# Optimization experiments

Hardware: AMD Instinct MI355X
Metric: run time of the kernel (lower is better)

Reference implementation:

```python
import jax
import jax.numpy as jnp
from jax import lax

D_MODEL = 1024
BATCH = 16
SEQ = 256
DEPTH = 4
DEC_BATCH = 2
DEC_SEQ = 1024
PAST_LEN = 256

GRID_W = 64
EPS = 1e-6
QBLOCK = 128
ROPE_BASE = 10000.0
H_A = 8
NOPE_DIM = 64
ROPE_DIM = 32
V_DIM = 64
QK_DIM = NOPE_DIM + ROPE_DIM
Q_RANK = 256
KV_RANK = 128
W_A = H_A * V_DIM
H_B = 4
DH_B = 128
W_B = H_B * DH_B
CHUNK = 64
W_C = 512
CONV_W = 3
H_D = 8
DH_D = 64
W_D = H_D * DH_D
WIN_R = 8
WIN_C = 16
EVEN_SPLITS = (Q_RANK, KV_RANK, ROPE_DIM, W_A, W_B, W_B, W_B, 2 * H_B, 2 * H_B, W_B, W_B)
EVEN_IN = Q_RANK + KV_RANK + ROPE_DIM + W_A + 5 * W_B + 4 * H_B
ODD_SPLITS = (W_C, W_C, W_C, W_C, W_D, W_D, W_D, W_D)
ODD_IN = 4 * W_C + 4 * W_D


def rms_norm(x, g):
    xf = x.astype(jnp.float32)
    y = xf * lax.rsqrt(jnp.mean(xf * xf, axis=-1, keepdims=True) + EPS)
    return (y * g.astype(jnp.float32)).astype(x.dtype)


def split_cols(u, sizes):
    out, start = [], 0
    for sz in sizes:
        out.append(u[..., start:start + sz])
        start += sz
    return out


def modulation(cond, w, b):
    mod = jax.nn.silu(cond) @ w + b
    shift, scale, gate = jnp.split(mod[:, None, :], 3, axis=-1)
    return shift, scale, gate


def _rotate_half(x, ang):
    cos = jnp.cos(ang)[None, :, None, :].astype(x.dtype)
    sin = jnp.sin(ang)[None, :, None, :].astype(x.dtype)
    x1, x2 = jnp.split(x, 2, axis=-1)
    return jnp.concatenate([x1 * cos - x2 * sin, x1 * sin + x2 * cos], axis=-1)


def axial_rope(x):
    n_tok = x.shape[1]
    t = jnp.arange(n_tok)
    row = (t // GRID_W).astype(jnp.float32)
    col = (t % GRID_W).astype(jnp.float32)
    nf = ROPE_DIM // 4
    inv = ROPE_BASE ** (-jnp.arange(nf, dtype=jnp.float32) / nf)
    xr, xc = jnp.split(x, 2, axis=-1)
    return jnp.concatenate([_rotate_half(xr, row[:, None] * inv), _rotate_half(xc, col[:, None] * inv)], axis=-1)


def rope_tail(x):
    return jnp.concatenate([x[..., :NOPE_DIM], axial_rope(x[..., NOPE_DIM:])], axis=-1)


def block_attention(q, k, v):
    b, sq, h, d = q.shape
    nb = sq // QBLOCK
    scale = d ** -0.5
    qb = jnp.moveaxis(q.reshape(b, nb, QBLOCK, h, d), 1, 0)

    def one_block(qblk):
        s = jnp.einsum('bqhd,bkhd->bhqk', qblk, k, preferred_element_type=jnp.float32) * scale
        p = jax.nn.softmax(s, axis=-1).astype(v.dtype)
        return jnp.einsum('bhqk,bkhd->bqhd', p, v)

    out = lax.map(one_block, qb)
    return jnp.moveaxis(out, 0, 1).reshape(b, sq, h, v.shape[-1])


def mla_keys_values(ckv, kpe, w_kv_b, k_norm):
    b, s, _ = ckv.shape
    kv = (ckv @ w_kv_b).reshape(b, s, H_A, NOPE_DIM + V_DIM)
    k_nope, v = kv[..., :NOPE_DIM], kv[..., NOPE_DIM:]
    k_pe = jnp.broadcast_to(kpe[:, :, None, :], (b, s, H_A, ROPE_DIM))
    k = rms_norm(jnp.concatenate([k_nope, k_pe], axis=-1), k_norm)
    return k, v


def mlstm_chunkwise(q, k, v, i_pre, f_pre, C0, n0, m0):
    b, s, h, d = q.shape
    nc = s // CHUNK

    def chunks(a):
        return jnp.moveaxis(a.reshape((b, nc, CHUNK) + a.shape[2:]), (1, 3), (0, 2))

    xs = (chunks(q), chunks(k * (d ** -0.5)), chunks(v), chunks(i_pre), chunks(jax.nn.log_sigmoid(f_pre)))
    tri = jnp.tril(jnp.ones((CHUNK, CHUNK), dtype=bool))

    def step(carry, inp):
        C, n, m = carry
        qc, kc, vc, ic, lf = inp
        cum = jnp.cumsum(lf, axis=-1)
        inter = cum + m[..., None]
        dmat = jnp.where(tri, cum[..., :, None] - cum[..., None, :] + ic[..., None, :], -jnp.inf)
        m_t = jnp.maximum(inter, jnp.max(dmat, axis=-1))
        w_inter = jnp.exp(inter - m_t)
        sc = jnp.einsum('bhtd,bhsd->bhts', qc, kc) * jnp.exp(dmat - m_t[..., None])
        num = w_inter[..., None] * jnp.einsum('bhtd,bhde->bhte', qc, C) + jnp.einsum('bhts,bhse->bhte', sc, vc)
        qn = w_inter * jnp.einsum('bhtd,bhd->bht', qc, n) + jnp.sum(sc, axis=-1)
        h_out = num / jnp.maximum(jnp.abs(qn), jnp.exp(-m_t))[..., None]
        cum_last = cum[..., -1]
        dec = cum_last[..., None] - cum + ic
        m_new = jnp.maximum(cum_last + m, jnp.max(dec, axis=-1))
        w_state = jnp.exp(cum_last + m - m_new)
        wk = jnp.exp(dec - m_new[..., None])
        C_new = w_state[..., None, None] * C + jnp.einsum('bhs,bhsd,bhse->bhde', wk, kc, vc)
        n_new = w_state[..., None] * n + jnp.einsum('bhs,bhsd->bhd', wk, kc)
        return (C_new, n_new, m_new), h_out

    final, hs = lax.scan(step, (C0, n0, m0), xs)
    h_seq = jnp.moveaxis(hs, (0, 2), (1, 3)).reshape(b, s, h, d)
    return final, h_seq


def mlstm_bidirectional(q, k, v, i_pre, f_pre, C0, n0, m0):
    dt = q.dtype
    q, k, v, i_pre, f_pre = (a.astype(jnp.float32) for a in (q, k, v, i_pre, f_pre))
    C0, n0, m0 = (a.astype(jnp.float32) for a in (C0, n0, m0))
    (Cf, nf, mf), h_f = mlstm_chunkwise(q, k, v, i_pre[:, :, 0], f_pre[:, :, 0], C0[:, 0], n0[:, 0], m0[:, 0])

    def flip(a):
        return jnp.flip(a, axis=1)

    (Cb, nb, mb), h_b = mlstm_chunkwise(flip(q), flip(k), flip(v), flip(i_pre[:, :, 1]), flip(f_pre[:, :, 1]),
                                        C0[:, 1], n0[:, 1], m0[:, 1])
    h = (h_f + flip(h_b)).astype(dt)
    return h, jnp.stack([Cf, Cb], axis=1), jnp.stack([nf, nb], axis=1), jnp.stack([mf, mb], axis=1)


def short_conv(u, w, bias):
    up = jnp.pad(u, ((0, 0), (1, 1), (0, 0)))
    return up[:, :-2] * w[0] + up[:, 1:-1] * w[1] + up[:, 2:] * w[2] + bias


def neighbourhood_attention(q, k, v, k_ctx, v_ctx, rpb):
    b, n, h, d = q.shape
    rows = n // GRID_W
    kr = min(WIN_R, rows)
    scale = d ** -0.5
    r = jnp.arange(rows)
    band = jnp.clip(r - kr // 2, 0, rows - kr)[:, None] + jnp.arange(kr)[None, :]
    col = jnp.arange(GRID_W)
    c0 = jnp.clip(col - WIN_C // 2, 0, GRID_W - WIN_C)
    col_ok = (col[None, :] >= c0[:, None]) & (col[None, :] < c0[:, None] + WIN_C)
    dr = band - r[:, None] + (WIN_R - 1)
    dc = jnp.clip(col[None, :] - col[:, None], -(WIN_C - 1), WIN_C - 1) + (WIN_C - 1)
    bias = rpb[:, dr[:, None, :, None], dc[None, :, None, :]].astype(jnp.float32)
    qg = q.reshape(b, rows, GRID_W, h, d)
    kg = k.reshape(b, rows, GRID_W, h, d)[:, band]
    vg = v.reshape(b, rows, GRID_W, h, d)[:, band].reshape(b, rows, kr * GRID_W, h, d)
    s_win = jnp.einsum('brqhd,brkwhd->bhrqkw', qg, kg, preferred_element_type=jnp.float32) * scale + bias[None]
    s_win = jnp.where(col_ok[None, None, None, :, None, :], s_win, -jnp.inf).reshape(b, h, rows, GRID_W, kr * GRID_W)
    s_ctx = jnp.einsum('brqhd,bkhd->bhrqk', qg, k_ctx, preferred_element_type=jnp.float32) * scale
    p = jax.nn.softmax(jnp.concatenate([s_win, s_ctx], axis=-1), axis=-1).astype(v.dtype)
    p_win, p_ctx = p[..., :kr * GRID_W], p[..., kr * GRID_W:]
    out = jnp.einsum('bhrqk,brkhd->brqhd', p_win, vg) + jnp.einsum('bhrqk,bkhd->brqhd', p_ctx, v_ctx)
    return out.reshape(b, n, h, d)


def even_mixer(h, lp, ctx=None):
    b, s, _ = h.shape
    qa, kva, kpe, g_a, q_m, k_m, v_m, i_m, f_m, o_m, g_m = split_cols(h @ lp['w_in'], EVEN_SPLITS)
    q = rms_norm((rms_norm(qa, lp['q_a_norm']) @ lp['w_q_b']).reshape(b, s, H_A, QK_DIM), lp['q_norm'])
    ckv = rms_norm(kva, lp['kv_a_norm'])
    k, v = mla_keys_values(ckv, kpe, lp['w_kv_b'], lp['k_norm'])
    i_pre = i_m.reshape(b, s, 2, H_B) + lp['b_i']
    f_pre = f_m.reshape(b, s, 2, H_B) + lp['b_f']
    if ctx is None:
        C0 = jnp.zeros((b, 2, H_B, DH_B, DH_B), jnp.float32)
        n0 = jnp.zeros((b, 2, H_B, DH_B), jnp.float32)
        m0 = jnp.zeros((b, 2, H_B), jnp.float32)
    else:
        ckv_c, kpe_c, C0, n0, m0 = ctx
        q, k = rope_tail(q), rope_tail(k)
        k_c, v_c = mla_keys_values(ckv_c, kpe_c, lp['w_kv_b'], lp['k_norm'])
        k = jnp.concatenate([k_c, k], axis=1)
        v = jnp.concatenate([v_c, v], axis=1)
    att = block_attention(q, k, v).reshape(b, s, W_A) * jax.nn.silu(g_a)
    hm, C_fin, n_fin, m_fin = mlstm_bidirectional(
        q_m.reshape(b, s, H_B, DH_B), k_m.reshape(b, s, H_B, DH_B), v_m.reshape(b, s, H_B, DH_B),
        i_pre, f_pre, C0, n0, m0)
    hm = rms_norm(hm, lp['h_norm'].reshape(H_B, DH_B)).reshape(b, s, W_B)
    hm = hm * jax.nn.sigmoid(o_m) * jax.nn.silu(g_m)
    out = jnp.concatenate([att, hm], axis=-1) @ lp['w_out']
    return out, (ckv, kpe, C_fin.astype(h.dtype), n_fin.astype(h.dtype), m_fin.astype(h.dtype))


def odd_mixer(h, lp, ctx=None):
    b, s, _ = h.shape
    xc, bc, cc, g_c, q_d, k_d, v_d, g_d = split_cols(h @ lp['w_in'], ODD_SPLITS)
    conv_out = bc * short_conv(cc * xc, lp['conv_w'], lp['conv_b']) * jax.nn.silu(g_c)
    q = rms_norm(q_d.reshape(b, s, H_D, DH_D), lp['q_norm'])
    k = rms_norm(k_d.reshape(b, s, H_D, DH_D), lp['k_norm'])
    v = v_d.reshape(b, s, H_D, DH_D)
    if ctx is None:
        na = block_attention(q, k, v)
    else:
        k_c, v_c = ctx
        na = neighbourhood_attention(q, k, v, k_c, v_c, lp['rpb'])
    na = na.reshape(b, s, W_D) * jax.nn.silu(g_d)
    out = jnp.concatenate([conv_out, na], axis=-1) @ lp['w_out']
    return out, (k, v)


def setup_inputs(seed: int = 0) -> dict:
    key = jax.random.key(seed)
    keys = jax.random.split(key, 48)
    ks = iter([keys[i] for i in range(48)])

    def nrm(shape, scale=1.0):
        return scale * jax.random.normal(next(ks), shape, jnp.float32)

    def gain(shape):
        return 1.0 + nrm(shape, 0.05)

    ne = (DEPTH + 1) // 2
    no = DEPTH // 2
    D = D_MODEL
    return {
        'x_prompt': nrm((BATCH, SEQ, D)),
        'x_sample': nrm((DEC_BATCH, DEC_SEQ, D)),
        'c': nrm((DEC_BATCH, D)),
        'cache_mla_ckv': nrm((DEC_BATCH, ne, PAST_LEN, KV_RANK)),
        'cache_mla_kpe': nrm((DEC_BATCH, ne, PAST_LEN, ROPE_DIM)),
        'state_mlstm_C': nrm((DEC_BATCH, ne, 2, H_B, DH_B, DH_B), 0.05),
        'state_mlstm_n': nrm((DEC_BATCH, ne, 2, H_B, DH_B), 0.05),
        'state_mlstm_m': 2.0 + nrm((DEC_BATCH, ne, 2, H_B), 0.5),
        'cache_na_k': nrm((DEC_BATCH, no, PAST_LEN, H_D, DH_D)),
        'cache_na_v': nrm((DEC_BATCH, no, PAST_LEN, H_D, DH_D)),
# ... rest of the reference not shown
```

## Files before the change

kernel.hip:

```cpp
#include <hip/hip_runtime.h>
#include <cstdio>
#include <cstdint>
#include <math.h>

#define GAS __attribute__((address_space(1)))
#define LAS __attribute__((address_space(3)))
typedef unsigned short bf16;
typedef unsigned v4u __attribute__((ext_vector_type(4)));
typedef unsigned v2u __attribute__((ext_vector_type(2)));
typedef float f32x4 __attribute__((ext_vector_type(4)));
typedef float f32x2 __attribute__((ext_vector_type(2)));
typedef float f32x16 __attribute__((ext_vector_type(16)));
typedef short bf16x8 __attribute__((ext_vector_type(8)));
typedef __bf16 bh8 __attribute__((ext_vector_type(8)));
typedef __bf16 bh2 __attribute__((ext_vector_type(2)));
typedef GAS unsigned gu32;
#define RLX_AGENT __ATOMIC_RELAXED, __HIP_MEMORY_SCOPE_AGENT
#define LDS_WAIT() asm volatile("s_waitcnt lgkmcnt(0)" ::: "memory")
#define VM_WAIT() asm volatile("s_waitcnt vmcnt(0)" ::: "memory")

constexpr int DM = 1024, NP = 4096, NS = 2048, NT = 6144;
constexpr int UE = 3584, UO = 4096;
constexpr float EPS = 1e-6f;
constexpr int CE_QA = 0, CE_KVA = 256, CE_GA = 384, CE_QM = 896, CE_KM = 1408, CE_VM = 1920, CE_OM = 2432, CE_GM = 2944, CE_KPE = 3456;
constexpr int CO_XC = 0, CO_BC = 512, CO_CC = 1024, CO_GC = 1536, CO_QD = 2048, CO_KD = 2560, CO_VD = 3072, CO_GD = 3584;
constexpr size_t O_Y = 0, O_CKV = 6291456, O_KPE = 7340032, O_C = 7602176, O_N = 11796480, O_M = 11829248, O_NK = 11829504, O_NV = 16023808;
constexpr size_t MiB = 1u << 20;
constexpr size_t WS_CTL = 0, CTL_ZERO_BYTES = 65536;
constexpr size_t WS_ROPE = 65536;
constexpr size_t WS_MOD = 131072;
constexpr size_t WS_AG = 327680;
constexpr size_t WS_WTEV = 1 * MiB;
constexpr size_t WS_WTOD = 17 * MiB;
constexpr size_t WS_WTOUT = 33 * MiB;
constexpr size_t WS_WTQB = 41 * MiB;
constexpr size_t WS_WTKVB = 42 * MiB;
constexpr size_t WS_NAKC = 43 * MiB;
constexpr size_t WS_NAVC = 44 * MiB;
constexpr size_t WS_C0T = 45 * MiB;
constexpr size_t WS_H = 47 * MiB;
constexpr size_t WS_U = 59 * MiB;
constexpr size_t WS_Z = 107 * MiB;
constexpr size_t WS_GATES = 119 * MiB;
constexpr size_t WS_Q = 120 * MiB;
constexpr size_t WS_KM = 129 * MiB;
constexpr size_t WS_VTM = 139 * MiB;
constexpr size_t WS_VTO = 146 * MiB;
constexpr size_t WS_LT = 152 * MiB;
constexpr size_t WS_NL = 200 * MiB;
constexpr int KROWS = 6656;

__device__ __forceinline__ unsigned pk2(float lo, float hi) { f32x2 v = {lo, hi}; bh2 b = __builtin_convertvector(v, bh2); return __builtin_bit_cast(unsigned, b); }
__device__ __forceinline__ float bf2f(unsigned u16) { return __builtin_bit_cast(float, u16 << 16); }
__device__ __forceinline__ float bflo(unsigned u) { return __builtin_bit_cast(float, u << 16); }
__device__ __forceinline__ float bfhi(unsigned u) { return __builtin_bit_cast(float, u & 0xffff0000u); }
__device__ __forceinline__ float silu_f(float x) { return x / (1.f + __expf(-x)); }
__device__ __forceinline__ float sigmoid_f(float x) { return 1.f / (1.f + __expf(-x)); }
__device__ __forceinline__ float logsigmoid_f(float x) { return fminf(x, 0.f) - log1pf(expf(-fabsf(x))); }
__device__ __forceinline__ int cond_of_row(int r) { return r < NP ? 0 : 1 + ((r - NP) >> 10); }
__device__ __forceinline__ float wave_sum(float v) {
#pragma unroll
    for (int o = 1; o < 64; o <<= 1) v += __shfl_xor(v, o);
    return v;
}
__device__ __forceinline__ float wave_max(float v) {
#pragma unroll
    for (int o = 1; o < 64; o <<= 1) v = fmaxf(v, __shfl_xor(v, o));
    return v;
}
__device__ __forceinline__ f32x16 mfma32(bh8 a, bh8 b, f32x16 c) { return __builtin_amdgcn_mfma_f32_32x32x16_bf16(a, b, c, 0, 0, 0); }
__device__ __forceinline__ bh8 ld16(const bf16* p) { return *(const bh8*)p; }
__device__ __forceinline__ bh8 ld2x8(const bf16* p0, const bf16* p1) { v2u a = *(const v2u*)p0, b = *(const v2u*)p1; v4u v = {a.x, a.y, b.x, b.y}; return __builtin_bit_cast(bh8, v); }
__device__ __forceinline__ bh8 pfrag(const f32x16& p, int s) {
    v4u v; v.x = pk2(p[8 * s + 0], p[8 * s + 1]); v.y = pk2(p[8 * s + 2], p[8 * s + 3]); v.z = pk2(p[8 * s + 4], p[8 * s + 5]); v.w = pk2(p[8 * s + 6], p[8 * s + 7]);
    return __builtin_bit_cast(bh8, v);
}
__device__ __forceinline__ int crow(int i, int hh) { return (i & 3) + 8 * (i >> 2) + 4 * hh; }
__device__ __forceinline__ void st4bf(bf16* p, float a, float b, float c, float d) { v2u v; v.x = pk2(a, b); v.y = pk2(c, d); *(v2u*)p = v; }

namespace pg8 {
#define PG8_LAS __attribute__((address_space(3)))
typedef unsigned short bf16_t;
// ... 804 lines not shown
    if (w < 2) { const int dir = w; const int row = R0 + lane;
        const float lf = logsigmoid_f(GT[(size_t)row * 16 + 8 + dir * 4 + h] + a.in[22][j * 8 + dir * 4 + h]);
        const float ii = GT[(size_t)row * 16 + dir * 4 + h] + a.in[21][j * 8 + dir * 4 + h];
        const float P = scan_incl_sum(lf, lane); const float T = __shfl(P, 63);
        const float dec = (dir == 0 ? (T - P) : (P - lf)) + ii;
        const float am = wave_max(dec);
        wgt[dir * 64 + lane] = expf(dec - am);
        if (lane == 0) { AG[((dir * 4 + h) * 96 + gc) * 2] = am; AG[((dir * 4 + h) * 96 + gc) * 2 + 1] = T; }
    }
    __syncthreads();
    stage_T(U + (size_t)R0 * UE + CE_KM + h * 128, UE, KwT, wgt, KwT + 128 * 72, wgt + 64, w, lane);
    stage_T(U + (size_t)R0 * UE + CE_VM + h * 128, UE, VT, nullptr, nullptr, nullptr, w, lane);
    __syncthreads();
    { const int dir = w >> 2, db = w & 3; const size_t ub = (size_t)((dir * 4 + h) * 96 + gc);
      bh8 bfr[4];
#pragma unroll
      for (int ks = 0; ks < 4; ++ks) bfr[ks] = ld16(KwT + dir * 128 * 72 + (32 * db + r) * 72 + 16 * ks + 8 * hh);
#pragma unroll
      for (int eb = 0; eb < 4; ++eb) { f32x16 acc;
#pragma unroll
          for (int i = 0; i < 16; ++i) acc[i] = 0.f;
#pragma unroll
          for (int ks = 0; ks < 4; ++ks) acc = mfma32(ld16(VT + (32 * eb + r) * 72 + 16 * ks + 8 * hh), bfr[ks], acc);
          float* dst = LT + ub * 16384 + 32 * db + r;
#pragma unroll
          for (int i = 0; i < 16; ++i) dst[(32 * eb + crow(i, hh)) * 128] = acc[i]; }
      if (tid < 256) { const int dr = tid >> 7, d = tid & 127; const bf16* p = KwT + dr * 128 * 72 + d * 72; float s = 0.f;
#pragma unroll 8
          for (int q = 0; q < 64; ++q) s += bf2f(p[q]);
          NL[(size_t)((dr * 4 + h) * 96 + gc) * 128 + d] = s; } }
    __syncthreads();
}

__device__ __forceinline__ void unit_mlstm_out(const Args& a, const Ctx& X, int j, int h, int gc) {
    const bf16* U = (const bf16*)(a.ws + WS_U); const float* GT = (const float*)(a.ws + WS_GATES);
    const float* AG = (const float*)(a.ws + WS_AG); const float* LT = (const float*)(a.ws + WS_LT); const float* NL = (const float*)(a.ws + WS_NL);
    const float* C0T = (const float*)(a.ws + WS_C0T);
    bf16* Z = (bf16*)(a.ws + WS_Z);
    unsigned char* L = X.ldsg;
    bf16* Qs = (bf16*)L; bf16* Ks = (bf16*)(L + 17408); bf16* VT = (bf16*)(L + 34816); bf16* CT = (bf16*)(L + 53248);
    float* ctm = (float*)(L + 88064); float* bb = ctm + 128; float* wint = bb + 128; float* emt = wint + 128;
    float* nprev = emt + 128;
    float* coef = nprev + 128;
    float* mprev = coef + 40;
    float* ssq = mprev + 8;
    const int tid = opaque_v(X.tid), lane = tid & 63, w = opaque_s(X.wave), r = lane & 31, hh = lane >> 5, R0 = gc * 64;
    int c, nc, gc0, initmat = -1, bs = 0;
    if (gc < 64) { c = gc & 3; nc = 4; gc0 = gc - c; }
    else { const int g2 = gc - 64; bs = g2 >> 4; c = g2 & 15; nc = 16; gc0 = 64 + 16 * bs; initmat = (bs * 2 + j) * 2 * 4; }
    if (tid == 0 || tid == 64) { const int dir = tid >> 6;
        const float* ag = AG + (size_t)((dir * 4 + h) * 96 + gc0) * 2;
        const float m0 = initmat >= 0 ? a.in[7][initmat + dir * 4 + h] : 0.f;
        float m = m0, sfx = 0.f;
        for (int q = 0; q < 20; ++q) coef[dir * 20 + q] = 0.f;
        if (dir == 0) { for (int i = 0; i < c; ++i) m = fmaxf(ag[2 * i + 1] + m, ag[2 * i]);
            for (int q = c - 1; q >= 0; --q) { coef[q] = expf(ag[2 * q] + sfx - m); sfx += ag[2 * q + 1]; } }
        else { for (int i = nc - 1; i > c; --i) m = fmaxf(ag[2 * i + 1] + m, ag[2 * i]);
            for (int q = c + 1; q < nc; ++q) { coef[20 + q] = expf(ag[2 * q] + sfx - m); sfx += ag[2 * q + 1]; } }
        coef[dir * 20 + 16] = initmat >= 0 ? expf(sfx + m0 - m) : 0.f;
        mprev[dir] = m; }
#pragma unroll
    for (int i = 0; i < 2; ++i) { const int q = tid + 512 * i, row = q >> 4, cc = q & 15;
        *(v4u*)(Qs + row * 136 + 8 * cc) = *(const v4u*)(U + (size_t)(R0 + row) * UE + CE_QM + h * 128 + 8 * cc);
        *(v4u*)(Ks + row * 136 + 8 * cc) = *(const v4u*)(U + (size_t)(R0 + row) * UE + CE_KM + h * 128 + 8 * cc); }
    stage_T(U + (size_t)R0 * UE + CE_VM + h * 128, UE, VT, nullptr, nullptr, nullptr, w, lane);
    __syncthreads();
    if (w < 2) { const int dir = w; const int row = R0 + lane;
        const float lf = logsigmoid_f(GT[(size_t)row * 16 + 8 + dir * 4 + h] + a.in[22][j * 8 + dir * 4 + h]);
        const float ii = GT[(size_t)row * 16 + dir * 4 + h] + a.in[21][j * 8 + dir * 4 + h];
        const float P = scan_incl_sum(lf, lane); const float T = __shfl(P, 63);
        const float cum = dir == 0 ? P : (T - P + lf);
        const float bv = ii - cum;
        const float pm = dir == 0 ? scan_incl_max(bv, lane) : scan_incl_max_rev(bv, lane);
        const float mp = mprev[dir];
        const float mt = cum + fmaxf(mp, pm);
        ctm[dir * 64 + lane] = cum - mt; bb[dir * 64 + lane] = bv; wint[dir * 64 + lane] = expf(cum + mp - mt); emt[dir * 64 + lane] = expf(-mt); }
    __syncthreads();
    const int tb = w & 1, eb = w >> 1, tau = 32 * tb + r;
    bh8 qf[8];
#pragma unroll
    for (int ks = 0; ks < 8; ++ks) qf[ks] = ld16(Qs + (32 * tb + r) * 136 + 16 * ks + 8 * hh);
    f32x16 hsum;
#pragma unroll
    for (int i = 0; i < 16; ++i) hsum[i] = 0.f;
#pragma unroll 1
    for (int dir = 0; dir < 2; ++dir) {
        { f32x4 acc[8];
#pragma unroll
          for (int i = 0; i < 8; ++i) acc[i] = (f32x4){0.f, 0.f, 0.f, 0.f};
          float nacc = 0.f;
          const int qlo = dir == 0 ? 0 : c + 1, qhi = dir == 0 ? c : nc;
#pragma unroll 1
          for (int q = qlo; q < qhi; ++q) { const float cf = coef[dir * 20 + q];
              const float* src = LT + (size_t)((dir * 4 + h) * 96 + gc0 + q) * 16384 + tid * 4;
#pragma unroll
              for (int i = 0; i < 8; ++i) acc[i] += cf * *(const f32x4*)(src + 2048 * i);
              if (tid < 128) nacc += cf * NL[(size_t)((dir * 4 + h) * 96 + gc0 + q) * 128 + tid]; }
          if (initmat >= 0) { const float cf = coef[dir * 20 + 16];
              const float* src = C0T + (size_t)(initmat + dir * 4 + h) * 16384 + tid * 4;
#pragma unroll
              for (int i = 0; i < 8; ++i) acc[i] += cf * *(const f32x4*)(src + 2048 * i);
              if (tid < 128) nacc += cf * a.in[6][(size_t)(initmat + dir * 4 + h) * 128 + tid]; }
#pragma unroll
          for (int i = 0; i < 8; ++i) { const int idx = tid * 4 + 2048 * i; st4bf(CT + (idx >> 7) * 136 + (idx & 127), acc[i].x, acc[i].y, acc[i].z, acc[i].w); }
          if (tid < 128) nprev[tid] = nacc; }
        __syncthreads();
        const float ct = ctm[dir * 64 + tau], wi = wint[dir * 64 + tau];
        f32x16 p[2]; float rs = 0.f;
#pragma unroll
        for (int sb = 0; sb < 2; ++sb) {
#pragma unroll
            for (int i = 0; i < 16; ++i) p[sb][i] = 0.f;
#pragma unroll
            for (int ks = 0; ks < 8; ++ks) p[sb] = mfma32(ld16(Ks + (32 * sb + r) * 136 + 16 * ks + 8 * hh), qf[ks], p[sb]);
#pragma unroll
            for (int g = 0; g < 4; ++g) { const f32x4 b4 = *(const f32x4*)(bb + dir * 64 + 32 * sb + 8 * g + 4 * hh);
#pragma unroll
                for (int e = 0; e < 4; ++e) { const int sg = 32 * sb + 8 * g + 4 * hh + e; const bool ok = dir == 0 ? (sg <= tau) : (sg >= tau);
                    const float v = ok ? p[sb][4 * g + e] * KSC * __expf(ct + b4[e]) : 0.f; p[sb][4 * g + e] = v; rs += v; } }
        }
        rs += __shfl_xor(rs, 32);
        float qd = 0.f;
#pragma unroll
        for (int ks = 0; ks < 8; ++ks) { const v4u qq = __builtin_bit_cast(v4u, qf[ks]); const float* np = nprev + 16 * ks + 8 * hh;
            qd += bflo(qq.x) * np[0] + bfhi(qq.x) * np[1] + bflo(qq.y) * np[2] + bfhi(qq.y) * np[3] + bflo(qq.z) * np[4] + bfhi(qq.z) * np[5] + bflo(qq.w) * np[6] + bfhi(qq.w) * np[7]; }
        qd += __shfl_xor(qd, 32);
        const float qn = wi * qd + rs;
        f32x16 acc;
#pragma unroll
        for (int i = 0; i < 16; ++i) acc[i] = 0.f;
#pragma unroll
        for (int ks = 0; ks < 8; ++ks) acc = mfma32(ld16(CT + (32 * eb + r) * 136 + 16 * ks + 8 * hh), qf[ks], acc);
#pragma unroll
        for (int i = 0; i < 16; ++i) acc[i] *= wi;
        const bf16* vp = VT + (32 * eb + r) * 72 + 4 * hh;
        acc = mfma32(ld2x8(vp, vp + 8), pfrag(p[0], 0), acc);
        acc = mfma32(ld2x8(vp + 16, vp + 24), pfrag(p[0], 1), acc);
        acc = mfma32(ld2x8(vp + 32, vp + 40), pfrag(p[1], 0), acc);
        acc = mfma32(ld2x8(vp + 48, vp + 56), pfrag(p[1], 1), acc);
        const float inv = 1.f / fmaxf(fabsf(qn), emt[dir * 64 + tau]);
#pragma unroll
        for (int i = 0; i < 16; ++i) hsum[i] += acc[i] * inv;
        __syncthreads();
    }
    { float ss = 0.f;
#pragma unroll
      for (int i = 0; i < 16; ++i) ss += hsum[i] * hsum[i];
      ss += __shfl_xor(ss, 32);
      if (hh == 0) ssq[(tb * 4 + eb) * 32 + r] = ss; }
    __syncthreads();
    { const float tot = ssq[(tb * 4 + 0) * 32 + r] + ssq[(tb * 4 + 1) * 32 + r] + ssq[(tb * 4 + 2) * 32 + r] + ssq[(tb * 4 + 3) * 32 + r];
      const float rstd = rsqrtf(tot * (1.f / 128.f) + EPS);
      const int row = R0 + tau; const float* hn = a.in[23] + j * 512 + h * 128;
#pragma unroll
      for (int g = 0; g < 4; ++g) { const int e0 = 32 * eb + 8 * g + 4 * hh;
          const f32x4 gn = *(const f32x4*)(hn + e0);
          const v2u om = *(const v2u*)(U + (size_t)row * UE + CE_OM + h * 128 + e0), gm = *(const v2u*)(U + (size_t)row * UE + CE_GM + h * 128 + e0);
          st4bf(Z + (size_t)row * DM + 512 + h * 128 + e0,
                hsum[4 * g] * rstd * gn.x * sigmoid_f(bflo(om.x)) * silu_f(bflo(gm.x)), hsum[4 * g + 1] * rstd * gn.y * sigmoid_f(bfhi(om.x)) * silu_f(bfhi(gm.x)),
                hsum[4 * g + 2] * rstd * gn.z * sigmoid_f(bflo(om.y)) * silu_f(bflo(gm.y)), hsum[4 * g + 3] * rstd * gn.w * sigmoid_f(bfhi(om.y)) * silu_f(bfhi(gm.y))); } }
    __syncthreads();
}

__device__ __forceinline__ void unit_mlstm_fin(const Args& a, const Ctx& X, int j, int u) {
    const float* AG = (const float*)(a.ws + WS_AG); const float* LT = (const float*)(a.ws + WS_LT); const float* NL = (const float*)(a.ws + WS_NL);
    const int b = u >> 3, h = (u >> 1) & 3, dir = u & 1, tid = opaque_v(X.tid), gc0 = 4 * b;
    float* T = (float*)X.ldsg;
    float* coef = T + 128 * 129;
    if (tid == 0) { const float* ag = AG + (size_t)((dir * 4 + h) * 96 + gc0) * 2; float m = 0.f, sfx = 0.f;
        if (dir == 0) { for (int i = 0; i < 4; ++i) m = fmaxf(ag[2 * i + 1] + m, ag[2 * i]); for (int q = 3; q >= 0; --q) { coef[q] = expf(ag[2 * q] + sfx - m); sfx += ag[2 * q + 1]; } }
        else { for (int i = 3; i >= 0; --i) m = fmaxf(ag[2 * i + 1] + m, ag[2 * i]); for (int q = 0; q < 4; ++q) { coef[q] = expf(ag[2 * q] + sfx - m); sfx += ag[2 * q + 1]; } }
        coef[4] = m; }
    __syncthreads();
    f32x4 acc[8];
#pragma unroll
    for (int i = 0; i < 8; ++i) acc[i] = (f32x4){0.f, 0.f, 0.f, 0.f};
    float nacc = 0.f;
#pragma unroll 1
    for (int q = 0; q < 4; ++q) { const float cf = coef[q]; const float* src = LT + (size_t)((dir * 4 + h) * 96 + gc0 + q) * 16384 + tid * 4;
#pragma unroll
        for (int i = 0; i < 8; ++i) acc[i] += cf * *(const f32x4*)(src + 2048 * i);
        if (tid < 128) nacc += cf * NL[(size_t)((dir * 4 + h) * 96 + gc0 + q) * 128 + tid]; }
#pragma unroll
    for (int i = 0; i < 8; ++i) { const int idx = tid * 4 + 2048 * i, e = idx >> 7, d = idx & 127; float* tp = T + e * 129 + d; tp[0] = acc[i].x; tp[1] = acc[i].y; tp[2] = acc[i].z; tp[3] = acc[i].w; }
    __syncthreads();
    const size_t sb = (size_t)((b * 2 + j) * 2 + dir) * 4 + h;
    for (int i = 0; i < 32; ++i) { const int idx = tid + 512 * i, d = idx >> 7, e = idx & 127; a.out[O_C + sb * 16384 + idx] = T[e * 129 + d]; }
    if (tid < 128) a.out[O_N + sb * 128 + tid] = nacc;
    if (tid == 0) a.out[O_M + sb] = coef[4];
    __syncthreads();
}

__device__ __forceinline__ void unit_conv(const Args& a, const Ctx& X, int j, int t) {
    const bf16* U = (const bf16*)(a.ws + WS_U); bf16* Z = (bf16*)(a.ws + WS_Z);
    const int ch = opaque_v(X.tid), R0 = t * 16;
    const float w0 = a.in[26][j * 1536 + ch], w1 = a.in[26][j * 1536 + 512 + ch], w2 = a.in[26][j * 1536 + 1024 + ch], cb = a.in[27][j * 512 + ch];
    const int S = R0 < NP ? 256 : 1024; const int s0 = R0 < NP ? (R0 & 255) : ((R0 - NP) & 1023);
    const bf16* u = U + (size_t)R0 * UO;
    float xm = s0 > 0 ? bf2f((u - UO)[CO_CC + ch]) * bf2f((u - UO)[CO_XC + ch]) : 0.f;
    float x0 = bf2f(u[CO_CC + ch]) * bf2f(u[CO_XC + ch]);
    for (int i = 0; i < 16; ++i) {
        const bf16* un = u + UO;
        const float xp = (s0 + i < S - 1) ? bf2f(un[CO_CC + ch]) * bf2f(un[CO_XC + ch]) : 0.f;
        const float cv = xm * w0 + x0 * w1 + xp * w2 + cb;
        const float o = bf2f(u[CO_BC + ch]) * cv * silu_f(bf2f(u[CO_GC + ch]));
        Z[(size_t)(R0 + i) * DM + ch] = (bf16)(pk2(o, 0.f) & 0xffffu);
        xm = x0; x0 = xp; u = un;
    }
}


constexpr int NPHASES = 19;

__device__ __forceinline__ void phase_gemm1(const Args& a, const Ctx& X, int l) {
    const int j = l >> 1; const bool even = (l & 1) == 0;
    pg8::Gemm g{(const bf16*)(a.ws + WS_H), even ? (const bf16*)(a.ws + WS_WTEV) + (size_t)j * 3584 * 1024 : (const bf16*)(a.ws + WS_WTOD) + (size_t)j * 4096 * 1024, NT, even ? UE : UO, DM};
    pg8::StaticOrder S; S.init(NT, even ? UE : UO, X.G, X.bid);
    pg8::EpiU E{(bf16*)(a.ws + WS_U), even ? UE : UO, even ? (float*)(a.ws + WS_GATES) : nullptr, even ? nullptr : (bf16*)(a.ws + WS_VTO)};
    pg8::gemm_phase<pg8::EpiU, pg8::StaticOrder, true, true>(X.lds, g, S, E);
}
__device__ __forceinline__ void phase_gemm2(const Args& a, const Ctx& X, int l) {
    pg8::Gemm g{(const bf16*)(a.ws + WS_Z), (const bf16*)(a.ws + WS_WTOUT) + (size_t)l * 1024 * 1024, NT, DM, DM};
    pg8::StaticOrder S; S.init(NT, DM, X.G, X.bid);
    pg8::EpiY E{a.out, l == 0 ? a.in[0] : a.out, l == 0 ? a.in[1] : a.out + (size_t)NP * DM, (const float*)(a.ws + WS_MOD) + l * 3 * 3072};
    pg8::gemm_phase<pg8::EpiY, pg8::StaticOrder, true, true>(X.lds, g, S, E);
}
__device__ __forceinline__ void phase_e2(const Args& a, const Ctx& X, int j) {
    for (int u = X.bid; u < 584; u += X.G) {
        if (u < 96) unit_mla_q(a, X, j, u);
        else if (u < 192) unit_mla_kv(a, X, j, u - 96);
        else if (u < 200) unit_mla_kv(a, X, j, -1 - (u - 192));
        else { const int v = u - 200; unit_mlstm_L(a, X, j, v / 96, v % 96); }
    }
}
__device__ __forceinline__ void phase_e3(const Args& a, const Ctx& X, int j) {
    for (int u = X.bid; u < 1024; u += X.G) {
        if (u < 512) unit_mla_attn(a, X, u);
        else if (u < 896) { const int v = u - 512; unit_mlstm_out(a, X, j, v / 96, v % 96); }
        else unit_mlstm_fin(a, X, j, u - 896);
    }
}
__device__ __forceinline__ void phase_o2(const Args& a, const Ctx& X, int j) {
    for (int u = X.bid; u < 896; u += X.G) {
        if (u < 256) unit_na(a, X, j, u);
        else if (u < 512) unit_odd_attn(a, X, j, u - 256);
        else unit_conv(a, X, j, u - 512);
    }
}


#ifndef REP_P0A
#define REP_P0A 1
#endif
#ifndef REP_NORM
#define REP_NORM 1
#endif
#ifndef REP_G1
#define REP_G1 1
#endif
#ifndef REP_E2
#define REP_E2 1
#endif
#ifndef REP_E3
#define REP_E3 1
#endif
#ifndef REP_O2
#define REP_O2 1
#endif
#ifndef PHMASK
#define PHMASK 0x7f
#endif
#define PH_NOP(...) ((void)0)
#if PHMASK & 1
#define PH_P0A phase_p0a
#else
#define PH_P0A PH_NOP
#endif
#if PHMASK & 2
#define PH_NORM phase_norm
#else
#define PH_NORM PH_NOP
#endif
#if PHMASK & 4
#define PH_G1 phase_gemm1
#else
#define PH_G1 PH_NOP
#endif
#if PHMASK & 8
#define PH_E2 phase_e2
#else
#define PH_E2 PH_NOP
#endif
#if PHMASK & 16
#define PH_E3 phase_e3
#else
#define PH_E3 PH_NOP
#endif
#if PHMASK & 32
#define PH_O2 phase_o2
#else
#define PH_O2 PH_NOP
#endif
#if PHMASK & 64
#define PH_G2 phase_gemm2
#else
#define PH_G2 PH_NOP
#endif
__global__ void __launch_bounds__(NTHR, 2) mega_fwd(Args args) {
    extern __shared__ __attribute__((aligned(16))) unsigned char lds[];
    Ctx X; X.lds = (LAS unsigned char*)lds; X.ldsg = lds;
    X.tid = threadIdx.x; X.lane = X.tid & 63; X.wave = __builtin_amdgcn_readfirstlane(X.tid >> 6); X.G = gridDim.x; X.bid = blockIdx.x;
    volatile LAS unsigned* MISC = (volatile LAS unsigned*)(X.lds + MISC_OFF);
    if (X.tid < 32) MISC[X.tid] = 0u;
    __syncthreads();
    const int lo = args.ph_lo, hi = args.ph_hi;
    XcdBarrier bar; bar.bar = (unsigned*)(args.ws + WS_CTL) + CW_BAR; bar.x = 0; bar.st = MISC + 8;
    if (hi - lo > 1) bar = xcd_barrier_post((unsigned*)(args.ws + WS_CTL) + CW_BAR, MISC + 8);
    int ph = 0;
#define RUN(n, body) do { if (ph >= lo && ph < hi) { for (int rp = 0; rp < (n); ++rp) { body; if (ph + 1 < hi || rp + 1 < (n)) xcd_barrier(bar); } } ++ph; } while (0)
    RUN(REP_P0A, PH_P0A(args, X));
    RUN(REP_NORM, PH_NORM(args, X, 0));
    for (int l = 0; l < 4; ++l) {
        const int j = l >> 1;
        RUN(REP_G1, PH_G1(args, X, l));
        if ((l & 1) == 0) { RUN(REP_E2, PH_E2(args, X, j)); RUN(REP_E3, PH_E3(args, X, j)); }
        else { RUN(REP_O2, PH_O2(args, X, j)); }
        RUN(1, PH_G2(args, X, l));
        if (l < 3) RUN(REP_NORM, PH_NORM(args, X, l + 1));
    }
#undef RUN
}

#ifndef MK_SPLIT
#define MK_SPLIT 0
#endif

extern "C" void kernel_launch(void* const* d_in, const int* in_sizes, int n_in, void* d_out, int out_size, void* d_ws, size_t ws_size, hipStream_t stream) {
    static int ready = 0;
    if (!ready) {
        if (hipFuncSetAttribute((const void*)mega_fwd, hipFuncAttributeMaxDynamicSharedMemorySize, LDS_BYTES) != hipSuccess) fprintf(stderr, "kernel_launch: hipFuncSetAttribute failed\n");
        int per_cu = 0;
        if (hipOccupancyMaxActiveBlocksPerMultiprocessor(&per_cu, (const void*)mega_fwd, NTHR, LDS_BYTES) != hipSuccess || per_cu < 1) fprintf(stderr, "kernel_launch: occupancy query says %d blocks per CU\n", per_cu);
        (void)hipGetLastError();
        ready = 1;
    }
    (void)hipMemsetAsync((char*)d_ws + WS_CTL, 0, CTL_ZERO_BYTES, stream);
    Args a{};
    for (int i = 0; i < 32; ++i) a.in[i] = (const float*)d_in[i];
    a.out = (float*)d_out; a.ws = (unsigned char*)d_ws;
#if MK_SPLIT
    for (int p = 0; p < NPHASES; ++p) { a.ph_lo = p; a.ph_hi = p + 1; hipLaunchKernelGGL(mega_fwd, dim3(256), dim3(NTHR), LDS_BYTES, stream, a); }
#else
    a.ph_lo = 0; a.ph_hi = NPHASES;
    hipLaunchKernelGGL(mega_fwd, dim3(256), dim3(NTHR), LDS_BYTES, stream, a);
#endif
}
```

Baseline: 1.051 ms.

## Precompute mLSTM inter-chunk state scan in separate phase; vectorise short conv

```diff
diff --git a/kernel.hip b/kernel.hip
--- a/kernel.hip
+++ b/kernel.hip
@@ -48,6 +48,9 @@
 constexpr size_t WS_VTO = 146 * MiB;
 constexpr size_t WS_LT = 152 * MiB;
 constexpr size_t WS_NL = 200 * MiB;
+constexpr size_t WS_CTB = 201 * MiB;
+constexpr size_t WS_NPV = 225 * MiB;
+constexpr size_t WS_MPV = 226 * MiB;
 constexpr int KROWS = 6656;
 
 __device__ __forceinline__ unsigned pk2(float lo, float hi) { f32x2 v = {lo, hi}; bh2 b = __builtin_convertvector(v, bh2); return __builtin_bit_cast(unsigned, b); }
@@ -918,39 +921,77 @@
     __syncthreads();
 }
 
+template <int NC, int NV>
+__device__ __forceinline__ void scan_body(const Args& a, int j, int tid, int dir, int h, int gc0, int sl, int initmat  , long outsb  ) {
+    const float* AG = (const float*)(a.ws + WS_AG); const float* LT = (const float*)(a.ws + WS_LT); const float* NL = (const float*)(a.ws + WS_NL);
+    bf16* CTB = (bf16*)(a.ws + WS_CTB); float* NPV = (float*)(a.ws + WS_NPV); float* MPV = (float*)(a.ws + WS_MPV);
+    const size_t ub0 = (size_t)((dir * 4 + h) * 96 + gc0);
+    const int e0 = sl * (NV * 2048) + tid * 4;
+    f32x4 Lv[NC][NV]; float nl[NC];
+    const bool don = tid < 128 && sl == 0;
+#pragma unroll
+    for (int c = 0; c < NC; ++c) {
+#pragma unroll
+        for (int i = 0; i < NV; ++i) Lv[c][i] = *(const f32x4*)(LT + (ub0 + c) * 16384 + e0 + 2048 * i);
+        nl[c] = don ? NL[(ub0 + c) * 128 + tid] : 0.f; }
+    f32x4 Cs[NV]; float ns = 0.f, m = 0.f;
+#pragma unroll
+    for (int i = 0; i < NV; ++i) Cs[i] = (f32x4){0.f, 0.f, 0.f, 0.f};
+    if (initmat >= 0) { const float* c0 = (const float*)(a.ws + WS_C0T) + (size_t)initmat * 16384;
+#pragma unroll
+        for (int i = 0; i < NV; ++i) Cs[i] = *(const f32x4*)(c0 + e0 + 2048 * i);
+        if (don) ns = a.in[6][(size_t)initmat * 128 + tid];
+        m = a.in[7][initmat]; }
+#pragma unroll
+    for (int p = 0; p < NC; ++p) {
+        const int c = dir ? NC - 1 - p : p;
+        const float ac = AG[(ub0 + c) * 2], Gc = AG[(ub0 + c) * 2 + 1];
+#pragma unroll
+        for (int i = 0; i < NV; ++i) { const int idx = e0 + 2048 * i; st4bf(CTB + (ub0 + c) * 16384 + idx, Cs[i].x, Cs[i].y, Cs[i].z, Cs[i].w); }
+        if (don) NPV[(ub0 + c) * 128 + tid] = ns;
+        if (tid == 0 && sl == 0) MPV[ub0 + c] = m;
+        const float mn = fmaxf(Gc + m, ac), ws = expf(Gc + m - mn), wl = expf(ac - mn);
+#pragma unroll
+        for (int i = 0; i < NV; ++i) Cs[i] = Cs[i] * ws + Lv[c][i] * wl;
+        ns = ns * ws + nl[c] * wl; m = mn;
+    }
+    if (outsb >= 0) {
+#pragma unroll
+        for (int i = 0; i < NV; ++i) { const int idx = e0 + 2048 * i, e = idx >> 7, d = idx & 127; float* o = a.out + O_C + (size_t)outsb * 16384 + e;
+            o[(d + 0) * 128] = Cs[i].x; o[(d + 1) * 128] = Cs[i].y; o[(d + 2) * 128] = Cs[i].z; o[(d + 3) * 128] = Cs[i].w; }
+        if (don) a.out[O_N + (size_t)outsb * 128 + tid] = ns;
+        if (tid == 0 && sl == 0) a.out[O_M + outsb] = m;
+    }
+}
+__device__ __forceinline__ void unit_mlstm_scan(const Args& a, const Ctx& X, int j, int s) {
+    const int tid = opaque_v(X.tid);
+    if (s < 256) { const int sl = s & 1, q = s >> 1, b = q >> 3, h = (q >> 1) & 3, dir = q & 1;
+        scan_body<4, 4>(a, j, tid, dir, h, 4 * b, sl, -1, (long)((b * 2 + j) * 2 + dir) * 4 + h); }
+    else { const int v = s - 256, sl = v & 7, q = v >> 3, bs = q >> 3, h = (q >> 1) & 3, dir = q & 1;
+        scan_body<16, 1>(a, j, tid, dir, h, 64 + 16 * bs, sl, ((bs * 2 + j) * 2 + dir) * 4 + h, -1); }
+}
+
 __device__ __forceinline__ void unit_mlstm_out(const Args& a, const Ctx& X, int j, int h, int gc) {
     const bf16* U = (const bf16*)(a.ws + WS_U); const float* GT = (const float*)(a.ws + WS_GATES);
-    const float* AG = (const float*)(a.ws + WS_AG); const float* LT = (const float*)(a.ws + WS_LT); const float* NL = (const float*)(a.ws + WS_NL);
-    const float* C0T = (const float*)(a.ws + WS_C0T);
+    const bf16* CTB = (const bf16*)(a.ws + WS_CTB); const float* NPV = (const float*)(a.ws + WS_NPV); const float* MPV = (const float*)(a.ws + WS_MPV);
     bf16* Z = (bf16*)(a.ws + WS_Z);
     unsigned char* L = X.ldsg;
     bf16* Qs = (bf16*)L; bf16* Ks = (bf16*)(L + 17408); bf16* VT = (bf16*)(L + 34816); bf16* CT = (bf16*)(L + 53248);
-    float* ctm = (float*)(L + 88064); float* bb = ctm + 128; float* wint = bb + 128; float* emt = wint + 128;
+    float* ctm = (float*)(L + 122880); float* bb = ctm + 128; float* wint = bb + 128; float* emt = wint + 128;
     float* nprev = emt + 128;
-    float* coef = nprev + 128;
-    float* mprev = coef + 40;
-    float* ssq = mprev + 8;
+    float* ssq = nprev + 256;
     const int tid = opaque_v(X.tid), lane = tid & 63, w = opaque_s(X.wave), r = lane & 31, hh = lane >> 5, R0 = gc * 64;
-    int c, nc, gc0, initmat = -1, bs = 0;
-    if (gc < 64) { c = gc & 3; nc = 4; gc0 = gc - c; }
-    else { const int g2 = gc - 64; bs = g2 >> 4; c = g2 & 15; nc = 16; gc0 = 64 + 16 * bs; initmat = (bs * 2 + j) * 2 * 4; }
-    if (tid == 0 || tid == 64) { const int dir = tid >> 6;
-        const float* ag = AG + (size_t)((dir * 4 + h) * 96 + gc0) * 2;
-        const float m0 = initmat >= 0 ? a.in[7][initmat + dir * 4 + h] : 0.f;
-        float m = m0, sfx = 0.f;
-        for (int q = 0; q < 20; ++q) coef[dir * 20 + q] = 0.f;
-        if (dir == 0) { for (int i = 0; i < c; ++i) m = fmaxf(ag[2 * i + 1] + m, ag[2 * i]);
-            for (int q = c - 1; q >= 0; --q) { coef[q] = expf(ag[2 * q] + sfx - m); sfx += ag[2 * q + 1]; } }
-        else { for (int i = nc - 1; i > c; --i) m = fmaxf(ag[2 * i + 1] + m, ag[2 * i]);
-            for (int q = c + 1; q < nc; ++q) { coef[20 + q] = expf(ag[2 * q] + sfx - m); sfx += ag[2 * q + 1]; } }
-        coef[dir * 20 + 16] = initmat >= 0 ? expf(sfx + m0 - m) : 0.f;
-        mprev[dir] = m; }
 #pragma unroll
     for (int i = 0; i < 2; ++i) { const int q = tid + 512 * i, row = q >> 4, cc = q & 15;
         *(v4u*)(Qs + row * 136 + 8 * cc) = *(const v4u*)(U + (size_t)(R0 + row) * UE + CE_QM + h * 128 + 8 * cc);
         *(v4u*)(Ks + row * 136 + 8 * cc) = *(const v4u*)(U + (size_t)(R0 + row) * UE + CE_KM + h * 128 + 8 * cc); }
+#pragma unroll
+    for (int dir = 0; dir < 2; ++dir) { const size_t ub = (size_t)((dir * 4 + h) * 96 + gc);
+#pragma unroll
+        for (int i = 0; i < 4; ++i) { const int q = tid + 512 * i, e = q >> 4, cc = q & 15;
+            *(v4u*)(CT + dir * 128 * 136 + e * 136 + 8 * cc) = *(const v4u*)(CTB + ub * 16384 + e * 128 + 8 * cc); } }
+    if (tid < 256) nprev[tid] = NPV[(size_t)(((tid >> 7) * 4 + h) * 96 + gc) * 128 + (tid & 127)];
     stage_T(U + (size_t)R0 * UE + CE_VM + h * 128, UE, VT, nullptr, nullptr, nullptr, w, lane);
-    __syncthreads();
     if (w < 2) { const int dir = w; const int row = R0 + lane;
         const float lf = logsigmoid_f(GT[(size_t)row * 16 + 8 + dir * 4 + h] + a.in[22][j * 8 + dir * 4 + h]);
         const float ii = GT[(size_t)row * 16 + dir * 4 + h] + a.in[21][j * 8 + dir * 4 + h];
@@ -958,47 +999,30 @@
         const float cum = dir == 0 ? P : (T - P + lf);
         const float bv = ii - cum;
         const float pm = dir == 0 ? scan_incl_max(bv, lane) : scan_incl_max_rev(bv, lane);
-        const float mp = mprev[dir];
+        const float mp = MPV[(size_t)((dir * 4 + h) * 96 + gc)];
         const float mt = cum + fmaxf(mp, pm);
         ctm[dir * 64 + lane] = cum - mt; bb[dir * 64 + lane] = bv; wint[dir * 64 + lane] = expf(cum + mp - mt); emt[dir * 64 + lane] = expf(-mt); }
     __syncthreads();
     const int tb = w & 1, eb = w >> 1, tau = 32 * tb + r;
-    bh8 qf[8];
-#pragma unroll
-    for (int ks = 0; ks < 8; ++ks) qf[ks] = ld16(Qs + (32 * tb + r) * 136 + 16 * ks + 8 * hh);
+    const bf16* qp = Qs + (32 * tb + r) * 136 + 8 * hh;
     f32x16 hsum;
 #pragma unroll
     for (int i = 0; i < 16; ++i) hsum[i] = 0.f;
 #pragma unroll 1
     for (int dir = 0; dir < 2; ++dir) {
-        { f32x4 acc[8];
-#pragma unroll
-          for (int i = 0; i < 8; ++i) acc[i] = (f32x4){0.f, 0.f, 0.f, 0.f};
-          float nacc = 0.f;
-          const int qlo = dir == 0 ? 0 : c + 1, qhi = dir == 0 ? c : nc;
-#pragma unroll 1
-          for (int q = qlo; q < qhi; ++q) { const float cf = coef[dir * 20 + q];
-              const float* src = LT + (size_t)((dir * 4 + h) * 96 + gc0 + q) * 16384 + tid * 4;
-#pragma unroll
-              for (int i = 0; i < 8; ++i) acc[i] += cf * *(const f32x4*)(src + 2048 * i);
-              if (tid < 128) nacc += cf * NL[(size_t)((dir * 4 + h) * 96 + gc0 + q) * 128 + tid]; }
-          if (initmat >= 0) { const float cf = coef[dir * 20 + 16];
-              const float* src = C0T + (size_t)(initmat + dir * 4 + h) * 16384 + tid * 4;
-#pragma unroll
-              for (int i = 0; i < 8; ++i) acc[i] += cf * *(const f32x4*)(src + 2048 * i);
-              if (tid < 128) nacc += cf * a.in[6][(size_t)(initmat + dir * 4 + h) * 128 + tid]; }
-#pragma unroll
-          for (int i = 0; i < 8; ++i) { const int idx = tid * 4 + 2048 * i; st4bf(CT + (idx >> 7) * 136 + (idx & 127), acc[i].x, acc[i].y, acc[i].z, acc[i].w); }
-          if (tid < 128) nprev[tid] = nacc; }
-        __syncthreads();
+        const bf16* CTd = CT + dir * 128 * 136; const float* npv = nprev + dir * 128;
         const float ct = ctm[dir * 64 + tau], wi = wint[dir * 64 + tau];
-        f32x16 p[2]; float rs = 0.f;
+        f32x16 p[2]; float rs = 0.f, qd = 0.f;
+#pragma unroll
+        for (int i = 0; i < 16; ++i) { p[0][i] = 0.f; p[1][i] = 0.f; }
+#pragma unroll 2
+        for (int ks = 0; ks < 8; ++ks) { const bh8 q = ld16(qp + 16 * ks);
+            p[0] = mfma32(ld16(Ks + r * 136 + 16 * ks + 8 * hh), q, p[0]);
+            p[1] = mfma32(ld16(Ks + (32 + r) * 136 + 16 * ks + 8 * hh), q, p[1]);
+            const v4u qq = __builtin_bit_cast(v4u, q); const float* np = npv + 16 * ks + 8 * hh;
+            qd += bflo(qq.x) * np[0] + bfhi(qq.x) * np[1] + bflo(qq.y) * np[2] + bfhi(qq.y) * np[3] + bflo(qq.z) * np[4] + bfhi(qq.z) * np[5] + bflo(qq.w) * np[6] + bfhi(qq.w) * np[7]; }
 #pragma unroll
         for (int sb = 0; sb < 2; ++sb) {
-#pragma unroll
-            for (int i = 0; i < 16; ++i) p[sb][i] = 0.f;
-#pragma unroll
-            for (int ks = 0; ks < 8; ++ks) p[sb] = mfma32(ld16(Ks + (32 * sb + r) * 136 + 16 * ks + 8 * hh), qf[ks], p[sb]);
 #pragma unroll
             for (int g = 0; g < 4; ++g) { const f32x4 b4 = *(const f32x4*)(bb + dir * 64 + 32 * sb + 8 * g + 4 * hh);
 #pragma unroll
@@ -1006,17 +1030,13 @@
                     const float v = ok ? p[sb][4 * g + e] * KSC * __expf(ct + b4[e]) : 0.f; p[sb][4 * g + e] = v; rs += v; } }
         }
         rs += __shfl_xor(rs, 32);
-        float qd = 0.f;
-#pragma unroll
-        for (int ks = 0; ks < 8; ++ks) { const v4u qq = __builtin_bit_cast(v4u, qf[ks]); const float* np = nprev + 16 * ks + 8 * hh;
-            qd += bflo(qq.x) * np[0] + bfhi(qq.x) * np[1] + bflo(qq.y) * np[2] + bfhi(qq.y) * np[3] + bflo(qq.z) * np[4] + bfhi(qq.z) * np[5] + bflo(qq.w) * np[6] + bfhi(qq.w) * np[7]; }
         qd += __shfl_xor(qd, 32);
         const float qn = wi * qd + rs;
         f32x16 acc;
 #pragma unroll
         for (int i = 0; i < 16; ++i) acc[i] = 0.f;
-#pragma unroll
-        for (int ks = 0; ks < 8; ++ks) acc = mfma32(ld16(CT + (32 * eb + r) * 136 + 16 * ks + 8 * hh), qf[ks], acc);
+#pragma unroll 2
+        for (int ks = 0; ks < 8; ++ks) acc = mfma32(ld16(CTd + (32 * eb + r) * 136 + 16 * ks + 8 * hh), ld16(qp + 16 * ks), acc);
 #pragma unroll
         for (int i = 0; i < 16; ++i) acc[i] *= wi;
         const bf16* vp = VT + (32 * eb + r) * 72 + 4 * hh;
@@ -1027,7 +1047,6 @@
         const float inv = 1.f / fmaxf(fabsf(qn), emt[dir * 64 + tau]);
 #pragma unroll
         for (int i = 0; i < 16; ++i) hsum[i] += acc[i] * inv;
-        __syncthreads();
     }
     { float ss = 0.f;
 #pragma unroll
@@ -1047,56 +1066,39 @@
                 hsum[4 * g + 2] * rstd * gn.z * sigmoid_f(bflo(om.y)) * silu_f(bflo(gm.y)), hsum[4 * g + 3] * rstd * gn.w * sigmoid_f(bfhi(om.y)) * silu_f(bfhi(gm.y))); } }
     __syncthreads();
 }
-
-__device__ __forceinline__ void unit_mlstm_fin(const Args& a, const Ctx& X, int j, int u) {
-    const float* AG = (const float*)(a.ws + WS_AG); const float* LT = (const float*)(a.ws + WS_LT); const float* NL = (const float*)(a.ws + WS_NL);
-    const int b = u >> 3, h = (u >> 1) & 3, dir = u & 1, tid = opaque_v(X.tid), gc0 = 4 * b;
-    float* T = (float*)X.ldsg;
-    float* coef = T + 128 * 129;
-    if (tid == 0) { const float* ag = AG + (size_t)((dir * 4 + h) * 96 + gc0) * 2; float m = 0.f, sfx = 0.f;
-        if (dir == 0) { for (int i = 0; i < 4; ++i) m = fmaxf(ag[2 * i + 1] + m, ag[2 * i]); for (int q = 3; q >= 0; --q) { coef[q] = expf(ag[2 * q] + sfx - m); sfx += ag[2 * q + 1]; } }
-        else { for (int i = 3; i >= 0; --i) m = fmaxf(ag[2 * i + 1] + m, ag[2 * i]); for (int q = 0; q < 4; ++q) { coef[q] = expf(ag[2 * q] + sfx - m); sfx += ag[2 * q + 1]; } }
-        coef[4] = m; }
-    __syncthreads();
-    f32x4 acc[8];
-#pragma unroll
-    for (int i = 0; i < 8; ++i) acc[i] = (f32x4){0.f, 0.f, 0.f, 0.f};
-    float nacc = 0.f;
-#pragma unroll 1
-    for (int q = 0; q < 4; ++q) { const float cf = coef[q]; const float* src = LT + (size_t)((dir * 4 + h) * 96 + gc0 + q) * 16384 + tid * 4;
-#pragma unroll
-        for (int i = 0; i < 8; ++i) acc[i] += cf * *(const f32x4*)(src + 2048 * i);
-        if (tid < 128) nacc += cf * NL[(size_t)((dir * 4 + h) * 96 + gc0 + q) * 128 + tid]; }
-#pragma unroll
-    for (int i = 0; i < 8; ++i) { const int idx = tid * 4 + 2048 * i, e = idx >> 7, d = idx & 127; float* tp = T + e * 129 + d; tp[0] = acc[i].x; tp[1] = acc[i].y; tp[2] = acc[i].z; tp[3] = acc[i].w; }
-    __syncthreads();
-    const size_t sb = (size_t)((b * 2 + j) * 2 + dir) * 4 + h;
-    for (int i = 0; i < 32; ++i) { const int idx = tid + 512 * i, d = idx >> 7, e = idx & 127; a.out[O_C + sb * 16384 + idx] = T[e * 129 + d]; }
-    if (tid < 128) a.out[O_N + sb * 128 + tid] = nacc;
-    if (tid == 0) a.out[O_M + sb] = coef[4];
-    __syncthreads();
-}
-
 __device__ __forceinline__ void unit_conv(const Args& a, const Ctx& X, int j, int t) {
     const bf16* U = (const bf16*)(a.ws + WS_U); bf16* Z = (bf16*)(a.ws + WS_Z);
-    const int ch = opaque_v(X.tid), R0 = t * 16;
-    const float w0 = a.in[26][j * 1536 + ch], w1 = a.in[26][j * 1536 + 512 + ch], w2 = a.in[26][j * 1536 + 1024 + ch], cb = a.in[27][j * 512 + ch];
-    const int S = R0 < NP ? 256 : 1024; const int s0 = R0 < NP ? (R0 & 255) : ((R0 - NP) & 1023);
-    const bf16* u = U + (size_t)R0 * UO;
-    float xm = s0 > 0 ? bf2f((u - UO)[CO_CC + ch]) * bf2f((u - UO)[CO_XC + ch]) : 0.f;
-    float x0 = bf2f(u[CO_CC + ch]) * bf2f(u[CO_XC + ch]);
-    for (int i = 0; i < 16; ++i) {
-        const bf16* un = u + UO;
-        const float xp = (s0 + i < S - 1) ? bf2f(un[CO_CC + ch]) * bf2f(un[CO_XC + ch]) : 0.f;
-        const float cv = xm * w0 + x0 * w1 + xp * w2 + cb;
-        const float o = bf2f(u[CO_BC + ch]) * cv * silu_f(bf2f(u[CO_GC + ch]));
-        Z[(size_t)(R0 + i) * DM + ch] = (bf16)(pk2(o, 0.f) & 0xffffu);
-        xm = x0; x0 = xp; u = un;
-    }
-}
-
-
-constexpr int NPHASES = 19;
+    const int tid = opaque_v(X.tid), cg = (tid & 63) * 8, r0 = t * 32 + (tid >> 6) * 4;
+    const int S = r0 < NP ? 256 : 1024; const int s0 = r0 < NP ? (r0 & 255) : ((r0 - NP) & 1023);
+    v4u xc[6], cc[6], bc[4], gc[4];
+#pragma unroll
+    for (int i = 0; i < 6; ++i) { const int s = s0 - 1 + i; const bool ok = s >= 0 && s < S; const bf16* u = U + (size_t)(r0 - 1 + i) * UO;
+        xc[i] = ok ? *(const v4u*)(u + CO_XC + cg) : (v4u){0u, 0u, 0u, 0u}; cc[i] = ok ? *(const v4u*)(u + CO_CC + cg) : (v4u){0u, 0u, 0u, 0u}; }
+#pragma unroll
+    for (int i = 0; i < 4; ++i) { const bf16* u = U + (size_t)(r0 + i) * UO; bc[i] = *(const v4u*)(u + CO_BC + cg); gc[i] = *(const v4u*)(u + CO_GC + cg); }
+    float w0[8], w1[8], w2[8], cb[8];
+#pragma unroll
+    for (int q = 0; q < 2; ++q) { const f32x4 a0 = *(const f32x4*)(a.in[26] + j * 1536 + cg + 4 * q), a1 = *(const f32x4*)(a.in[26] + j * 1536 + 512 + cg + 4 * q),
+                                              a2 = *(const f32x4*)(a.in[26] + j * 1536 + 1024 + cg + 4 * q), a3 = *(const f32x4*)(a.in[27] + j * 512 + cg + 4 * q);
+#pragma unroll
+        for (int e = 0; e < 4; ++e) { w0[4 * q + e] = a0[e]; w1[4 * q + e] = a1[e]; w2[4 * q + e] = a2[e]; cb[4 * q + e] = a3[e]; } }
+    float x[6][8];
+#pragma unroll
+    for (int i = 0; i < 6; ++i) { const unsigned xr[4] = {xc[i].x, xc[i].y, xc[i].z, xc[i].w}, cr[4] = {cc[i].x, cc[i].y, cc[i].z, cc[i].w};
+#pragma unroll
+        for (int q = 0; q < 4; ++q) { x[i][2 * q] = bflo(xr[q]) * bflo(cr[q]); x[i][2 * q + 1] = bfhi(xr[q]) * bfhi(cr[q]); } }
+#pragma unroll
+    for (int i = 0; i < 4; ++i) { const unsigned br[4] = {bc[i].x, bc[i].y, bc[i].z, bc[i].w}, gr[4] = {gc[i].x, gc[i].y, gc[i].z, gc[i].w};
+        float o[8];
+#pragma unroll
+        for (int e = 0; e < 8; ++e) { const float bv = (e & 1) ? bfhi(br[e >> 1]) : bflo(br[e >> 1]), gv = (e & 1) ? bfhi(gr[e >> 1]) : bflo(gr[e >> 1]);
+            const float cv = x[i][e] * w0[e] + x[i + 1][e] * w1[e] + x[i + 2][e] * w2[e] + cb[e];
+            o[e] = bv * cv * silu_f(gv); }
+        v4u z; z.x = pk2(o[0], o[1]); z.y = pk2(o[2], o[3]); z.z = pk2(o[4], o[5]); z.w = pk2(o[6], o[7]);
+        *(v4u*)(Z + (size_t)(r0 + i) * DM + cg) = z; }
+}
+
+constexpr int NPHASES = 21;
 
 __device__ __forceinline__ void phase_gemm1(const Args& a, const Ctx& X, int l) {
     const int j = l >> 1; const bool even = (l & 1) == 0;
@@ -1119,15 +1121,20 @@
         else { const int v = u - 200; unit_mlstm_L(a, X, j, v / 96, v % 96); }
     }
 }
+__device__ __forceinline__ void phase_e2b(const Args& a, const Ctx& X, int j) {
+    for (int u = X.bid; u < 640; u += X.G) {
+        if (u < 256) unit_mla_attn(a, X, u);
+        else unit_mlstm_scan(a, X, j, u - 256);
+    }
+}
 __device__ __forceinline__ void phase_e3(const Args& a, const Ctx& X, int j) {
-    for (int u = X.bid; u < 1024; u += X.G) {
-        if (u < 512) unit_mla_attn(a, X, u);
-        else if (u < 896) { const int v = u - 512; unit_mlstm_out(a, X, j, v / 96, v % 96); }
-        else unit_mlstm_fin(a, X, j, u - 896);
+    for (int u = X.bid; u < 640; u += X.G) {
+        if (u < 384) unit_mlstm_out(a, X, j, u / 96, u % 96);
+        else unit_mla_attn(a, X, u - 384 + 256);
     }
 }
 __device__ __forceinline__ void phase_o2(const Args& a, const Ctx& X, int j) {
-    for (int u = X.bid; u < 896; u += X.G) {
+    for (int u = X.bid; u < 704; u += X.G) {
         if (u < 256) unit_na(a, X, j, u);
         else if (u < 512) unit_odd_attn(a, X, j, u - 256);
         else unit_conv(a, X, j, u - 512);
@@ -1146,6 +1153,9 @@
 #endif
 #ifndef REP_E2
 #define REP_E2 1
+#endif
+#ifndef REP_E2B
+#define REP_E2B 1
 #endif
 #ifndef REP_E3
 #define REP_E3 1
@@ -1179,8 +1189,10 @@
 #endif
 #if PHMASK & 16
 #define PH_E3 phase_e3
+#define PH_E2B phase_e2b
 #else
 #define PH_E3 PH_NOP
+#define PH_E2B PH_NOP
 #endif
 #if PHMASK & 32
 #define PH_O2 phase_o2
@@ -1209,7 +1221,7 @@
     for (int l = 0; l < 4; ++l) {
         const int j = l >> 1;
         RUN(REP_G1, PH_G1(args, X, l));
-        if ((l & 1) == 0) { RUN(REP_E2, PH_E2(args, X, j)); RUN(REP_E3, PH_E3(args, X, j)); }
+        if ((l & 1) == 0) { RUN(REP_E2, PH_E2(args, X, j)); RUN(REP_E2B, PH_E2B(args, X, j)); RUN(REP_E3, PH_E3(args, X, j)); }
         else { RUN(REP_O2, PH_O2(args, X, j)); }
         RUN(1, PH_G2(args, X, l));
         if (l < 3) RUN(REP_NORM, PH_NORM(args, X, l + 1));
```

Result: faster. 1.000 ms (-4.8%).
